# Kernel optimization log

Hardware: AMD Instinct MI355X
Metric: run time of the kernel (lower is better)

## Reference

```python
"""Hybrid decoder block with parallel head groups (Hymba-style integration).

Per layer (pre-RMSNorm everywhere, plain residual adds):
  x = x + 1/2 * SwiGLU_1(RMSNorm(x))                      # macaron half-step FFN
  h = RMSNorm(x); p = h @ W_in                            # one combined input projection
     p -> [u_A | v_A | z_B]
     A: chunked causal gMLP spatial gating  u * (W_s v + b), 8 heads, chunks of 128
     B: multi-scale causal pooling mixer, 4 channel groups, windows 2/4/8/16
  x = x + concat(A, B) @ W_out                            # one output projection
  x = x + 1/2 * SwiGLU_2(RMSNorm(x))                      # macaron half-step FFN
Final RMSNorm.

Inputs: x (BATCH, SEQ, D_MODEL) float32, per-layer params stacked on a leading DEPTH axis.
Output: (BATCH, SEQ, D_MODEL).
"""
import jax, jax.numpy as jnp
from jax import lax

D_MODEL = 1024
BATCH = 8
SEQ = 4096
DEPTH = 1

D_FF = 2816
D_MIX = D_MODEL
A_WIDTH = D_MIX // 2
A_HEADS = 8
A_HEAD_DIM = A_WIDTH // A_HEADS
CHUNK = 128
B_WIDTH = D_MIX - A_WIDTH
POOL_WINDOWS = (2, 4, 8, 16)
B_GROUPS = len(POOL_WINDOWS)
B_GROUP_DIM = B_WIDTH // B_GROUPS
IN_COLS = 2 * A_WIDTH + B_WIDTH
EPS = 1e-6


def rmsnorm(x, g):
    xf = x.astype(jnp.float32)
    r = lax.rsqrt(jnp.mean(xf * xf, axis=-1, keepdims=True) + EPS)
    return (xf * r).astype(x.dtype) * g


def swiglu(h, w_gate, w_up, w_down):
    return (jax.nn.silu(h @ w_gate) * (h @ w_up)) @ w_down


def gmlp_mixer(u, v, v_gain, w_s, b_s):
    bsz, seq, _ = u.shape
    u = jax.nn.gelu(u)
    v = jax.nn.gelu(v).reshape(bsz, seq, A_HEADS, A_HEAD_DIM)
    v = rmsnorm(v, v_gain.reshape(A_HEADS, A_HEAD_DIM))
    v = v.reshape(bsz, seq // CHUNK, CHUNK, A_HEADS, A_HEAD_DIM)
    causal = jnp.tril(jnp.ones((CHUNK, CHUNK), dtype=bool))
    w = jnp.where(causal[None], w_s, jnp.zeros_like(w_s))
    v = jnp.einsum('hts,bnshd->bnthd', w, v) + b_s.T[None, None, :, :, None]
    return u * v.reshape(bsz, seq, A_WIDTH)


def pool_mixer(z, w_pool, scale):
    bsz, seq, _ = z.shape
    zf = z.astype(jnp.float32)
    cs = jnp.concatenate([jnp.zeros((bsz, 1, B_WIDTH), jnp.float32),
                          jnp.cumsum(zf, axis=1)], axis=1)
    pos = jnp.arange(1, seq + 1, dtype=jnp.int32)
    outs = []
    for g, win in enumerate(POOL_WINDOWS):
        sl = slice(g * B_GROUP_DIM, (g + 1) * B_GROUP_DIM)
        c = cs[..., sl]
        upper = c[:, 1:]
        lower = jnp.concatenate([jnp.zeros((bsz, win - 1, B_GROUP_DIM), jnp.float32),
                                 c[:, :seq - win + 1]], axis=1)
        count = jnp.minimum(pos, win).astype(jnp.float32)[None, :, None]
        d = ((upper - lower) / count - zf[..., sl]).astype(z.dtype)
        outs.append(d @ w_pool[g])
    return jnp.concatenate(outs, axis=-1) * scale


def setup_inputs(seed: int = 0) -> dict:
    key = jax.random.key(seed)
    ks = jax.random.split(key, 20)
    f32 = jnp.float32
    L = DEPTH

    def nrm(k, shape, s):
        return jax.random.normal(k, shape, f32) * s

    def gain(k, shape):
        return 1.0 + 0.05 * jax.random.normal(k, shape, f32)

    return {
        "x": jax.random.normal(ks[0], (BATCH, SEQ, D_MODEL), f32),
        "ffn1_norm": gain(ks[1], (L, D_MODEL)),
        "ffn1_w_gate": nrm(ks[2], (L, D_MODEL, D_FF), D_MODEL ** -0.5),
        "ffn1_w_up": nrm(ks[3], (L, D_MODEL, D_FF), D_MODEL ** -0.5),
        "ffn1_w_down": nrm(ks[4], (L, D_FF, D_MODEL), D_FF ** -0.5),
        "mix_norm": gain(ks[5], (L, D_MODEL)),
        "w_in": nrm(ks[6], (L, D_MODEL, IN_COLS), D_MODEL ** -0.5),
        "gmlp_v_norm": gain(ks[7], (L, A_WIDTH)),
        "gmlp_w_s": nrm(ks[8], (L, A_HEADS, CHUNK, CHUNK), 0.5 * CHUNK ** -0.5),
        "gmlp_b_s": 1.0 + 0.1 * jax.random.normal(ks[9], (L, A_HEADS, CHUNK), f32),
        "pool_w": nrm(ks[10], (L, B_GROUPS, B_GROUP_DIM, B_GROUP_DIM), B_GROUP_DIM ** -0.5),
        "pool_scale": gain(ks[11], (L, B_WIDTH)),
        "w_out": nrm(ks[12], (L, D_MIX, D_MODEL), D_MIX ** -0.5),
        "ffn2_norm": gain(ks[13], (L, D_MODEL)),
        "ffn2_w_gate": nrm(ks[14], (L, D_MODEL, D_FF), D_MODEL ** -0.5),
        "ffn2_w_up": nrm(ks[15], (L, D_MODEL, D_FF), D_MODEL ** -0.5),
        "ffn2_w_down": nrm(ks[16], (L, D_FF, D_MODEL), D_FF ** -0.5),
        "final_norm": gain(ks[17], (D_MODEL,)),
    }


def reference(x, ffn1_norm, ffn1_w_gate, ffn1_w_up, ffn1_w_down, mix_norm, w_in,
              gmlp_v_norm, gmlp_w_s, gmlp_b_s, pool_w, pool_scale, w_out,
              ffn2_norm, ffn2_w_gate, ffn2_w_up, ffn2_w_down, final_norm):
    for l in range(DEPTH):
        x = x + 0.5 * swiglu(rmsnorm(x, ffn1_norm[l]), ffn1_w_gate[l], ffn1_w_up[l], ffn1_w_down[l])
        p = rmsnorm(x, mix_norm[l]) @ w_in[l]
        u_a = p[..., :A_WIDTH]
        v_a = p[..., A_WIDTH:2 * A_WIDTH]
        z_b = p[..., 2 * A_WIDTH:]
        y_a = gmlp_mixer(u_a, v_a, gmlp_v_norm[l], gmlp_w_s[l], gmlp_b_s[l])
        y_b = pool_mixer(z_b, pool_w[l], pool_scale[l])
        x = x + jnp.concatenate([y_a, y_b], axis=-1) @ w_out[l]
        x = x + 0.5 * swiglu(rmsnorm(x, ffn2_norm[l]), ffn2_w_gate[l], ffn2_w_up[l], ffn2_w_down[l])
    return rmsnorm(x, final_norm)
```

## Files before the change

kernel.hip:

```cpp
#include <hip/hip_runtime.h>
#include <hip/hip_cooperative_groups.h>
#include <cstdio>
#include <cstdint>
namespace cg = cooperative_groups;
#ifndef PHM
#define PHM 0x1ff
#endif
#ifndef PROBE_REP
#define PROBE_REP -1
#endif
#ifndef MK_LAUNCHES
#define MK_LAUNCHES 1
#endif
namespace pg8 {
#define PG8_LAS __attribute__((address_space(3)))
typedef unsigned short bf16_t;
typedef short bf16x8 __attribute__((ext_vector_type(8)));
typedef float f32x4 __attribute__((ext_vector_type(4)));
typedef unsigned u32x4 __attribute__((ext_vector_type(4)));
constexpr int BM = 256, BK = 64, HALF = 128, HTB = HALF * BK * 2  , STAGE_BYTES = 8 * HTB, NXCD = 8, WGM = 8;

__host__ __device__ __forceinline__ int lds_byte(int r, int c) { const int st = (r >> 4) * 2 + (c >> 5), rr = r & 15, cc = c & 31, ob = rr * 64 + cc * 2; return st * 1024 + (ob ^ (((ob >> 9) & 1) << 5)); }
__host__ __device__ __forceinline__ void stage_rc(int b, int& R, int& C) { const int st = b / 1024, sb = b % 1024, swz = sb ^ (((sb >> 9) & 1) << 5); R = (st >> 1) * 16 + swz / 64; C = (st & 1) * 32 + (swz % 64) / 2; }
__host__ __device__ __forceinline__ int perm32(int rho) { const int n = rho >> 4, i = rho & 15; return 8 * (i >> 2) + 4 * n + (i & 3); }

struct Unit { int pm, pn; };
struct Gemm { const bf16_t* A; const bf16_t* Bt; int M, N, K; };

struct StaticOrder {
    int nM, nN, nwg, G, c;
    __host__ __device__ void init(int M, int N, int G_, int c_) { nM = M / BM; nN = N / BM; nwg = nM * nN; G = G_; c = c_; }
    __host__ __device__ bool next(int i, Unit& u) const {
        const long L = (long)i * G + c; if (L >= nwg) return false;
        int wgid = (int)L; { const int q = nwg / NXCD, r = nwg % NXCD, xcd = wgid % NXCD, off = wgid / NXCD; wgid = (xcd < r ? xcd * (q + 1) : r * (q + 1) + (xcd - r) * q) + off; }
        const int nig = WGM * nN, gid = wgid / nig, fm = gid * WGM, gsz = (nM - fm) < WGM ? (nM - fm) : WGM;
        u.pm = fm + ((wgid % nig) % gsz); u.pn = (wgid % nig) / gsz; return true;
    }
    __device__ __forceinline__ void a_ready(const Unit&) const {}
    __device__ __forceinline__ void done(const Unit&) const {}
};
__device__ __forceinline__ unsigned cvt_pk_bf16(float lo, float hi) { unsigned r; asm volatile("v_cvt_pk_bf16_f32 %0, %1, %2" : "=v"(r) : "v"(lo), "v"(hi)); return r; }
template <class Epi, class Sched, bool ALIGN_EPI = false, bool SP2 = false>
__device__ __forceinline__ void gemm_phase(PG8_LAS unsigned char* lds, const Gemm g, const Sched& S, const Epi& E, const int tid) {
    const int wid = __builtin_amdgcn_readfirstlane(tid >> 6), lane = tid & 63, wr = wid >> 2, wc = wid & 3, fr = lane & 15, fq = lane >> 4;
    const int K = g.K, nt = K / BK;
    unsigned voffA[2], voffB[2];
#pragma unroll
    for (int i = 0; i < 2; ++i) { int R, C; stage_rc(tid * 16 + i * 8192, R, C); const int Rb = Epi::PERM ? ((R & ~31) + perm32(R & 31)) : R;
        voffA[i] = (unsigned)(R * K + C) * 2u; voffB[i] = (unsigned)(Rb * K + C) * 2u; }
    const size_t kstep = (size_t)(BK * 2);
    const size_t hstep = (size_t)HALF * K * 2;
    const size_t tstep = 2 * hstep;
    const unsigned ldsw = (unsigned)wid * 1024u;
    const int aoff = lds_byte(wr * 64 + fr, fq * 8), boff = lds_byte(wc * 32 + fr, fq * 8);
#define PG8_SA(b, h) (((b) * 2 + (h)) * HTB)
#define PG8_SB(b, h) ((4 + (b) * 2 + (h)) * HTB)
#define PG8_STAGE(bufoff, gbase, voff) do { _Pragma("unroll") for (int _i = 0; _i < 2; ++_i) \
        __builtin_amdgcn_global_load_lds((const unsigned*)((const char*)(gbase) + (voff)[_i]), (PG8_LAS unsigned*)(lds + (bufoff) + ldsw + _i * 8192), 16, 0, 0); } while (0)
#define PG8_LDA(dst, b, h) do { _Pragma("unroll") for (int m = 0; m < 4; ++m) _Pragma("unroll") for (int k = 0; k < 2; ++k) dst[m][k] = *(const PG8_LAS bf16x8*)(lds + PG8_SA(b, h) + aoff + m * 2048 + k * 1024); } while (0)
#define PG8_LDB(dst, b, h) do { _Pragma("unroll") for (int n = 0; n < 2; ++n) _Pragma("unroll") for (int k = 0; k < 2; ++k) dst[n][k] = *(const PG8_LAS bf16x8*)(lds + PG8_SB(b, h) + boff + n * 2048 + k * 1024); } while (0)
#define PG8_MMA(ai, bj, At, Bt) do { __builtin_amdgcn_s_setprio(1); _Pragma("unroll") for (int m = 0; m < 4; ++m) _Pragma("unroll") for (int n = 0; n < 2; ++n) _Pragma("unroll") for (int k = 0; k < 2; ++k) \
        acc[ai][bj][m][n] = __builtin_amdgcn_mfma_f32_16x16x32_bf16(Bt[n][k], At[m][k], acc[ai][bj][m][n], 0, 0, 0); __builtin_amdgcn_s_setprio(0); } while (0)
#define PG8_WAIT_V(n) asm volatile("s_waitcnt vmcnt(" #n ")" ::: "memory")
#define PG8_WAIT_L(n) asm volatile("s_waitcnt lgkmcnt(" #n ")" ::: "memory")
#define PG8_BAR __builtin_amdgcn_s_barrier()
#define PG8_SCHED __builtin_amdgcn_sched_barrier(0)
    Unit cur, nxt; int ui = 0;
    if (!S.next(0, cur)) return;
    f32x4 acc[2][2][4][2];
#pragma unroll
    for (int a = 0; a < 2; ++a)
#pragma unroll
        for (int b = 0; b < 2; ++b)
#pragma unroll
            for (int m = 0; m < 4; ++m)
#pragma unroll
                for (int n = 0; n < 2; ++n) acc[a][b][m][n] = (f32x4){0.f, 0.f, 0.f, 0.f};
    bf16x8 At[4][2], B0[2][2], B1[2][2];
    const char* cA = (const char*)g.A + (size_t)cur.pm * tstep; const char* cB = (const char*)g.Bt + (size_t)cur.pn * tstep;
    S.a_ready(cur);
    if constexpr (SP2) {
        PG8_STAGE(PG8_SB(0, 0), cB, voffB); PG8_STAGE(PG8_SB(0, 1), cB + hstep, voffB); PG8_STAGE(PG8_SA(0, 0), cA, voffA); PG8_STAGE(PG8_SA(0, 1), cA + hstep, voffA);
        if (wr == 1) PG8_BAR;
        PG8_WAIT_V(2); PG8_BAR;
        PG8_STAGE(PG8_SB(1, 0), cB + kstep, voffB); PG8_STAGE(PG8_SA(1, 0), cA + kstep, voffA); PG8_STAGE(PG8_SB(1, 1), cB + hstep + kstep, voffB);
        PG8_WAIT_V(6); PG8_BAR;
    } else {
        PG8_STAGE(PG8_SB(0, 0), cB, voffB); PG8_STAGE(PG8_SA(0, 0), cA, voffA); PG8_STAGE(PG8_SB(0, 1), cB + hstep, voffB); PG8_STAGE(PG8_SA(0, 1), cA + hstep, voffA);
        if (wr == 1) PG8_BAR;
        PG8_WAIT_V(4); PG8_BAR;
        PG8_STAGE(PG8_SB(1, 0), cB + kstep, voffB); PG8_STAGE(PG8_SA(1, 0), cA + kstep, voffA); PG8_STAGE(PG8_SB(1, 1), cB + hstep + kstep, voffB);
        PG8_WAIT_V(6); PG8_BAR;
    }
    for (;;) {
        const bool has_next = S.next(ui + 1, nxt);
        const char* nA = has_next ? (const char*)g.A + (size_t)nxt.pm * tstep : cA; const char* nB = has_next ? (const char*)g.Bt + (size_t)nxt.pn * tstep : cB;
        for (int t = 0; t < nt; t += 2) {
            const bool last = (t == nt - 2);
            const char* a1 = cA + (size_t)(t + 1) * kstep;
            const char* a2 = last ? nA : cA + (size_t)(t + 2) * kstep; const char* b2 = last ? nB : cB + (size_t)(t + 2) * kstep;
            const char* a3 = a2 + kstep; const char* b3 = b2 + kstep;
            if (last && has_next) S.a_ready(nxt);
            if constexpr (SP2) {
            PG8_LDB(B0, 0, 0); PG8_LDB(B1, 0, 1); PG8_SCHED; PG8_LDA(At, 0, 0); PG8_STAGE(PG8_SA(1, 1), a1 + hstep, voffA);
            PG8_WAIT_V(8); PG8_WAIT_L(0); PG8_BAR; PG8_MMA(0, 0, At, B0); PG8_MMA(0, 1, At, B1); PG8_BAR; PG8_SCHED;
            PG8_LDA(At, 0, 1); PG8_STAGE(PG8_SB(0, 0), b2, voffB); PG8_STAGE(PG8_SB(0, 1), b2 + hstep, voffB); PG8_STAGE(PG8_SA(0, 0), a2, voffA);
            PG8_WAIT_V(8); PG8_WAIT_L(0); PG8_BAR; PG8_MMA(1, 0, At, B0); PG8_MMA(1, 1, At, B1); PG8_BAR; PG8_SCHED;
            PG8_LDB(B0, 1, 0); PG8_LDB(B1, 1, 1); PG8_SCHED; PG8_LDA(At, 1, 0); PG8_STAGE(PG8_SA(0, 1), a2 + hstep, voffA);
            PG8_WAIT_V(8); PG8_WAIT_L(0); PG8_BAR; PG8_MMA(0, 0, At, B0); PG8_MMA(0, 1, At, B1); PG8_BAR; PG8_SCHED;
            PG8_LDA(At, 1, 1); PG8_STAGE(PG8_SB(1, 0), b3, voffB); PG8_STAGE(PG8_SB(1, 1), b3 + hstep, voffB); PG8_STAGE(PG8_SA(1, 0), a3, voffA);
            PG8_WAIT_V(8); PG8_WAIT_L(0); PG8_BAR; PG8_MMA(1, 0, At, B0); PG8_MMA(1, 1, At, B1); PG8_BAR; PG8_SCHED;
            } else {
            PG8_LDB(B0, 0, 0); PG8_SCHED; PG8_LDA(At, 0, 0); PG8_STAGE(PG8_SA(1, 1), a1 + hstep, voffA);
            PG8_WAIT_L(8); PG8_BAR; PG8_WAIT_L(0); PG8_MMA(0, 0, At, B0); PG8_BAR; PG8_SCHED;
            PG8_LDB(B1, 0, 1); PG8_STAGE(PG8_SB(0, 0), b2, voffB);
            PG8_BAR; PG8_WAIT_L(0); PG8_MMA(0, 1, At, B1); PG8_BAR;
            PG8_LDA(At, 0, 1); PG8_STAGE(PG8_SA(0, 0), a2, voffA);
            PG8_BAR; PG8_WAIT_L(0); PG8_MMA(1, 0, At, B0); PG8_BAR; PG8_SCHED;
            PG8_STAGE(PG8_SB(0, 1), b2 + hstep, voffB);
            PG8_WAIT_V(6); PG8_BAR; PG8_MMA(1, 1, At, B1); PG8_BAR;
            PG8_LDB(B0, 1, 0); PG8_SCHED; PG8_LDA(At, 1, 0); PG8_STAGE(PG8_SA(0, 1), a2 + hstep, voffA);
            PG8_WAIT_L(8); PG8_BAR; PG8_WAIT_L(0); PG8_MMA(0, 0, At, B0); PG8_BAR; PG8_SCHED;
            PG8_LDB(B1, 1, 1); PG8_STAGE(PG8_SB(1, 0), b3, voffB);
            PG8_BAR; PG8_WAIT_L(0); PG8_MMA(0, 1, At, B1); PG8_BAR;
            PG8_LDA(At, 1, 1); PG8_STAGE(PG8_SA(1, 0), a3, voffA);
            PG8_BAR; PG8_WAIT_L(0); PG8_MMA(1, 0, At, B0); PG8_BAR; PG8_SCHED;
            PG8_STAGE(PG8_SB(1, 1), b3 + hstep, voffB);
            PG8_WAIT_V(6); PG8_BAR; PG8_MMA(1, 1, At, B1); PG8_BAR;
            }
        }
        if constexpr (ALIGN_EPI) { if (wr == 0) PG8_BAR; }
        if constexpr (!Epi::AFTER_DRAIN) { E(acc, cur, wr, wc, fr, fq); S.done(cur); }
        if (!has_next) break;
#pragma unroll
        for (int a = 0; a < 2; ++a)
#pragma unroll
            for (int b = 0; b < 2; ++b)
#pragma unroll
                for (int m = 0; m < 4; ++m)
#pragma unroll
                    for (int n = 0; n < 2; ++n) acc[a][b][m][n] = (f32x4){0.f, 0.f, 0.f, 0.f};
        cur = nxt; cA = nA; cB = nB; ++ui;
        if constexpr (ALIGN_EPI) { if (wr == 1) PG8_BAR; }
    }
    PG8_WAIT_V(0);
    if constexpr (!ALIGN_EPI) { if (wr == 0) PG8_BAR; }
    PG8_BAR;
    if constexpr (Epi::AFTER_DRAIN) { E.fused(acc, cur, wr, wc, fr, fq, lds, wid, lane); S.done(cur); }
#undef PG8_SA
#undef PG8_SB
#undef PG8_STAGE
#undef PG8_LDA
#undef PG8_LDB
#undef PG8_MMA
#undef PG8_WAIT_V
#undef PG8_WAIT_L
#undef PG8_BAR
#undef PG8_SCHED
}
}

namespace mk {
using pg8::bf16_t; using pg8::f32x4; using pg8::u32x4; using pg8::bf16x8; using pg8::Unit;
#define LAS __attribute__((address_space(3)))
typedef unsigned u32x2 __attribute__((ext_vector_type(2)));
constexpr int M = 32768, D = 1024, FF = 2816, NIN = 1536, AW = 512, SEQ = 4096;
constexpr float EPS = 1e-6f;
constexpr int LDS_BYTES = 147456;
constexpr size_t MiB = 1u << 20;
constexpr size_t WS_W1A = 0 * MiB, WS_W1D = 11 * MiB, WS_W2A = 17 * MiB, WS_W2D = 28 * MiB, WS_WIN = 34 * MiB, WS_WOUT = 37 * MiB, WS_WM = 39 * MiB, WS_SS = 40 * MiB,
                 WS_XB = 42 * MiB, WS_ACT = 106 * MiB, WS_U = WS_ACT, WS_V = WS_ACT + 32 * MiB, WS_Z = WS_ACT + 64 * MiB, WS_Y = WS_ACT + 96 * MiB, WS_END = 282 * MiB;

__device__ __forceinline__ float silu_f(float g) { return g * __builtin_amdgcn_rcpf(1.0f + __builtin_amdgcn_exp2f(-1.4426950409f * g)); }
__device__ __forceinline__ float gelu_f(float v) { const float w = v + 0.044715f * v * v * v; return v * __builtin_amdgcn_rcpf(1.0f + __builtin_amdgcn_exp2f(-2.3022081981f * w)); }
__device__ __forceinline__ float bf_lo(unsigned w) { return __uint_as_float(w << 16); }
__device__ __forceinline__ float bf_hi(unsigned w) { return __uint_as_float(w & 0xffff0000u); }
__device__ __forceinline__ u32x4 pack8(const f32x4 a, const f32x4 b) { u32x4 w; w.x = pg8::cvt_pk_bf16(a[0], a[1]); w.y = pg8::cvt_pk_bf16(a[2], a[3]); w.z = pg8::cvt_pk_bf16(b[0], b[1]); w.w = pg8::cvt_pk_bf16(b[2], b[3]); return w; }
__device__ __forceinline__ float row_rstd(const float* ss, int row) { return __builtin_amdgcn_rsqf(ss[row] * (1.0f / 1024.0f) + EPS); }
constexpr size_t SS_STRIDE = 32768;

struct EpiSwiglu {
    static constexpr bool PERM = true, AFTER_DRAIN = false;
    bf16_t* O; const float* ss;
    __device__ __forceinline__ void operator()(const f32x4 (&acc)[2][2][4][2], const Unit& u, int wr, int wc, int fr, int fq) const {
        const int row0 = u.pm * 256 + wr * 64 + fr, col0 = u.pn * 128 + wc * 32 + 8 * fq;
        float r[2][4];
#pragma unroll
        for (int ai = 0; ai < 2; ++ai)
#pragma unroll
            for (int m = 0; m < 4; ++m) r[ai][m] = row_rstd(ss, row0 + ai * 128 + m * 16);
#pragma unroll
        for (int ai = 0; ai < 2; ++ai)
#pragma unroll
            for (int m = 0; m < 4; ++m) {
                const float rr = r[ai][m];
                f32x4 o0, o1;
#pragma unroll
                for (int e = 0; e < 4; ++e) { o0[e] = silu_f(acc[ai][0][m][0][e] * rr) * (acc[ai][1][m][0][e] * rr); o1[e] = silu_f(acc[ai][0][m][1][e] * rr) * (acc[ai][1][m][1][e] * rr); }
                *(u32x4*)(O + (size_t)(row0 + ai * 128 + m * 16) * FF + col0) = pack8(o0, o1);
            }
    }
};
struct EpiRes {
    static constexpr bool PERM = true, AFTER_DRAIN = false;
    const float* base; float* out; bf16_t* xb; float* ss; float alpha;
    __device__ __forceinline__ void operator()(const f32x4 (&acc)[2][2][4][2], const Unit& u, int wr, int wc, int fr, int fq) const {
        const unsigned off0 = (unsigned)(u.pm * 256 + wr * 64 + fr) * (unsigned)D + (unsigned)(u.pn * 256 + wc * 32 + 8 * fq);
        const unsigned sso = (unsigned)(u.pm * 256 + wr * 64 + fr);
#pragma unroll
        for (int ai = 0; ai < 2; ++ai)
#pragma unroll
            for (int m = 0; m < 4; ++m) {
                float sq = 0.f;
#pragma unroll
                for (int bj = 0; bj < 2; ++bj) {
                    const unsigned off = off0 + (unsigned)((ai * 128 + m * 16) * D + bj * 128);
                    const f32x4 b0 = *(const f32x4*)(base + off), b1 = *(const f32x4*)(base + off + 4);
                    const f32x4 v0 = b0 + acc[ai][bj][m][0] * alpha, v1 = b1 + acc[ai][bj][m][1] * alpha;
                    *(f32x4*)(out + off) = v0; *(f32x4*)(out + off + 4) = v1;
                    if (xb) *(u32x4*)(xb + off) = pack8(v0, v1);
                    sq += (v0[0] * v0[0] + v0[1] * v0[1]) + (v0[2] * v0[2] + v0[3] * v0[3]) + (v1[0] * v1[0] + v1[1] * v1[1]) + (v1[2] * v1[2] + v1[3] * v1[3]);
                }
                sq += __shfl_xor(sq, 16); sq += __shfl_xor(sq, 32);
                if (fq == 0) __hip_atomic_fetch_add(ss + sso + (unsigned)(ai * 128 + m * 16), sq, __ATOMIC_RELAXED, __HIP_MEMORY_SCOPE_AGENT);
                asm volatile("" ::: "memory");
            }
    }
};
struct EpiWin {
    static constexpr bool PERM = true, AFTER_DRAIN = false;
    bf16_t *U, *V, *Z; const float* ss;
    __device__ __forceinline__ void operator()(const f32x4 (&acc)[2][2][4][2], const Unit& u, int wr, int wc, int fr, int fq) const {
        const int row0 = u.pm * 256 + wr * 64 + fr;
        float r[2][4];
#pragma unroll
        for (int ai = 0; ai < 2; ++ai)
#pragma unroll
            for (int m = 0; m < 4; ++m) r[ai][m] = row_rstd(ss, row0 + ai * 128 + m * 16);
        if (u.pn < 2) {
            const int col0 = u.pn * 256 + wc * 32 + 8 * fq;
#pragma unroll
            for (int ai = 0; ai < 2; ++ai)
#pragma unroll
                for (int m = 0; m < 4; ++m) { const float rr = r[ai][m]; bf16_t* rowp = U + (size_t)(row0 + ai * 128 + m * 16) * AW + col0;
#pragma unroll
                    for (int bj = 0; bj < 2; ++bj) { f32x4 o0, o1;
#pragma unroll
                        for (int e = 0; e < 4; ++e) { o0[e] = gelu_f(acc[ai][bj][m][0][e] * rr); o1[e] = gelu_f(acc[ai][bj][m][1][e] * rr); }
                        *(u32x4*)(rowp + bj * 128) = pack8(o0, o1); } }
        } else if (u.pn < 4) {
            const int colb = 64 * ((u.pn - 2) * 4 + wc) + 8 * fq;
#pragma unroll
            for (int ai = 0; ai < 2; ++ai)
#pragma unroll
                for (int m = 0; m < 4; ++m) { const float rr = r[ai][m]; f32x4 g[2][2]; float sq = 0.f;
#pragma unroll
                    for (int bj = 0; bj < 2; ++bj)
#pragma unroll
                        for (int n = 0; n < 2; ++n)
#pragma unroll
                            for (int e = 0; e < 4; ++e) { const float t = gelu_f(acc[ai][bj][m][n][e] * rr); g[bj][n][e] = t; sq += t * t; }
                    sq += __shfl_xor(sq, 16); sq += __shfl_xor(sq, 32);
                    const float hr = __builtin_amdgcn_rsqf(sq * (1.0f / 64.0f) + EPS);
                    bf16_t* rowp = V + (size_t)(row0 + ai * 128 + m * 16) * AW + colb;
#pragma unroll
                    for (int bj = 0; bj < 2; ++bj) *(u32x4*)(rowp + 32 * bj) = pack8(g[bj][0] * hr, g[bj][1] * hr); }
        } else {
            const int col0 = (u.pn - 4) * 256 + wc * 32 + 8 * fq;
#pragma unroll
            for (int ai = 0; ai < 2; ++ai)
#pragma unroll
                for (int m = 0; m < 4; ++m) { const float rr = r[ai][m]; bf16_t* rowp = Z + (size_t)(row0 + ai * 128 + m * 16) * AW + col0;
#pragma unroll
                    for (int bj = 0; bj < 2; ++bj) *(u32x4*)(rowp + bj * 128) = pack8(acc[ai][bj][m][0] * rr, acc[ai][bj][m][1] * rr); }
        }
    }
};

__device__ __forceinline__ float wave_sum(float v) {
#pragma unroll
    for (int o = 1; o < 64; o <<= 1) v += __shfl_xor(v, o);
    return v;
}
__device__ __forceinline__ void p0_transpose_item(const float* src, int ld, int Kd, int k0, int scol0, bf16_t* dst, int drow0, const float* gk, LAS float* scr, int lane) {
    float tv[32];
#pragma unroll
    for (int i = 0; i < 32; ++i) { const int kk = 2 * i + (lane >> 5); tv[i] = src[(size_t)(k0 + kk) * ld + scol0 + (lane & 31)]; }
    if (gk) {
#pragma unroll
        for (int i = 0; i < 32; ++i) tv[i] *= gk[k0 + 2 * i + (lane >> 5)];
    }
#pragma unroll
    for (int i = 0; i < 32; ++i) scr[(2 * i + (lane >> 5)) * 33 + (lane & 31)] = tv[i];
    asm volatile("s_waitcnt lgkmcnt(0)" ::: "memory");
    const int c = lane & 7;
#pragma unroll
    for (int j = 0; j < 4; ++j) { const int n = (lane >> 3) + 8 * j; const LAS float* s = scr + (8 * c) * 33 + n;
        u32x4 o; o.x = pg8::cvt_pk_bf16(s[0 * 33], s[1 * 33]); o.y = pg8::cvt_pk_bf16(s[2 * 33], s[3 * 33]); o.z = pg8::cvt_pk_bf16(s[4 * 33], s[5 * 33]); o.w = pg8::cvt_pk_bf16(s[6 * 33], s[7 * 33]);
        *(u32x4*)(dst + (size_t)(drow0 + n) * Kd + k0 + 8 * c) = o; }
    asm volatile("s_waitcnt lgkmcnt(0)" ::: "memory");
}

struct Params { const float* in[18]; float* out; unsigned char* ws; int ph_lo, ph_hi; };

__device__ __forceinline__ void p0_prep(const Params& p, LAS unsigned char* lds, int tid, int wave, int lane) {
    unsigned char* ws = p.ws;
    LAS float* scr = (LAS float*)(lds + wave * 16384);
    const int gw = blockIdx.x * 8 + wave, NGW = gridDim.x * 8;
    constexpr int I_A = 16 * 176, I_D = 44 * 32, I_IN = 16 * 32, I_OUT = 16 * 32, I_ZP = 1024;
    constexpr int NITEMS = I_ZP + 2 * (I_A + I_D) + I_IN + I_OUT;
    for (int it = gw; it < NITEMS; it += NGW) {
        int r = it;
        if (r < I_ZP) {
            const int g = r >> 8, kb = (r >> 4) & 15, jb = r & 15, k = 64 * kb + lane;
            const float* __restrict__ wrow = p.in[6] + (size_t)k * NIN + 1024 + 128 * g;
            const float* __restrict__ wp = p.in[10] + (size_t)g * 16384 + 8 * jb;
            float a[8];
#pragma unroll
            for (int j = 0; j < 8; ++j) a[j] = 0.f;
#pragma unroll
            for (int b = 0; b < 4; ++b) { f32x4 w4[8];
#pragma unroll
                for (int q = 0; q < 8; ++q) w4[q] = *(const f32x4*)(wrow + 32 * b + 4 * q);
#pragma unroll
                for (int q = 0; q < 8; ++q)
#pragma unroll
                    for (int e = 0; e < 4; ++e) { const float* wpi = wp + (size_t)(32 * b + 4 * q + e) * 128;
#pragma unroll
                        for (int j = 0; j < 8; ++j) a[j] += w4[q][e] * wpi[j]; } }
            const float gm = p.in[5][k];
            bf16_t* dst = (bf16_t*)(ws + WS_WIN) + (size_t)(1024 + 128 * g + 8 * jb) * D + k;
#pragma unroll
            for (int j = 0; j < 8; ++j) dst[(size_t)j * D] = (bf16_t)(pg8::cvt_pk_bf16(a[j] * gm, 0.f) & 0xffffu);
            continue;
        }
        r -= I_ZP;
        if (r < 2 * (I_A + I_D)) {
            const int l = r >= (I_A + I_D); if (l) r -= (I_A + I_D);
            const float* nrm = l ? p.in[13] : p.in[1]; const float* wg = l ? p.in[14] : p.in[2]; const float* wu = l ? p.in[15] : p.in[3]; const float* wd = l ? p.in[16] : p.in[4];
            bf16_t* dA = (bf16_t*)(ws + (l ? WS_W2A : WS_W1A)); bf16_t* dD = (bf16_t*)(ws + (l ? WS_W2D : WS_W1D));
            if (r < I_A) { const int kb = r / 176, rb = r % 176, pn = rb >> 3, bj = (rb >> 2) & 1, c0 = (rb & 3) * 32;
                p0_transpose_item(bj ? wu : wg, FF, D, 64 * kb, 128 * pn + c0, dA, 32 * rb, nrm, scr, lane); }
            else { r -= I_A; const int kb = r / 32, rb = r % 32; p0_transpose_item(wd, D, FF, 64 * kb, 32 * rb, dD, 32 * rb, nullptr, scr, lane); }
            continue;
        }
        r -= 2 * (I_A + I_D);
        if (r < I_IN) { const int kb = r / 32, rb = r % 32; int sc;
            if (rb < 16) sc = 32 * rb; else { const int q = rb - 16, pn = q >> 3, bj = (q >> 2) & 1, wc = q & 3; sc = 512 + 64 * (4 * pn + wc) + 32 * bj; }
            p0_transpose_item(p.in[6], NIN, D, 64 * kb, sc, (bf16_t*)(ws + WS_WIN), 32 * rb, p.in[5], scr, lane); continue; }
        r -= I_IN;
        { const int kb = r / 32, rb = r % 32; p0_transpose_item(p.in[12], D, D, 64 * kb, 32 * rb, (bf16_t*)(ws + WS_WOUT), 32 * rb, nullptr, scr, lane); }
    }
    for (int e8 = blockIdx.x * 512 + tid; e8 < 8 * 128 * 128 / 8; e8 += gridDim.x * 512) {
        const int e = e8 * 8, t = (e >> 7) & 127, s0 = e & 127;
        const f32x4 a = *(const f32x4*)(p.in[8] + e), b = *(const f32x4*)(p.in[8] + e + 4); f32x4 ma, mb;
#pragma unroll
        for (int j = 0; j < 4; ++j) { ma[j] = (s0 + j <= t) ? a[j] : 0.f; mb[j] = (s0 + 4 + j <= t) ? b[j] : 0.f; }
        *(u32x4*)((bf16_t*)(ws + WS_WM) + e) = pack8(ma, mb);
    }
    bf16_t* XB = (bf16_t*)(ws + WS_XB); float* ss = (float*)(ws + WS_SS);
    for (int i = blockIdx.x * 512 + tid; i < 3 * M / 4; i += gridDim.x * 512) ((f32x4*)(ss + SS_STRIDE))[i] = (f32x4){0.f, 0.f, 0.f, 0.f};
    for (int m = gw; m < M; m += 4 * NGW) {
        f32x4 v[4][4];
#pragma unroll
        for (int q = 0; q < 4; ++q) { const int mq = (m + q * NGW < M) ? m + q * NGW : m; const f32x4* xr = (const f32x4*)(p.in[0] + (size_t)mq * D) + lane;
#pragma unroll
            for (int j = 0; j < 4; ++j) v[q][j] = __builtin_nontemporal_load(xr + 64 * j); }
#pragma unroll
        for (int q = 0; q < 4; ++q) { const int mq = m + q * NGW; if (mq < M) {
            float sq = 0.f;
#pragma unroll
            for (int j = 0; j < 4; ++j) sq += (v[q][j][0] * v[q][j][0] + v[q][j][1] * v[q][j][1]) + (v[q][j][2] * v[q][j][2] + v[q][j][3] * v[q][j][3]);
            sq = wave_sum(sq);
            u32x2* o = (u32x2*)(XB + (size_t)mq * D) + lane;
#pragma unroll
            for (int j = 0; j < 4; ++j) { u32x2 w; w.x = pg8::cvt_pk_bf16(v[q][j][0], v[q][j][1]); w.y = pg8::cvt_pk_bf16(v[q][j][2], v[q][j][3]); o[64 * j] = w; }
            if (lane == 0) ss[mq] = sq; } }
    }
}

__device__ __forceinline__ void p4_mixer(const Params& p, LAS unsigned char* lds, int tid, int wave, int lane) {
    unsigned char* ws = p.ws;
    const bf16_t* U = (const bf16_t*)(ws + WS_U); const bf16_t* V = (const bf16_t*)(ws + WS_V); const bf16_t* Z = (const bf16_t*)(ws + WS_Z); bf16_t* Y = (bf16_t*)(ws + WS_Y);
    const bf16_t* Wm = (const bf16_t*)(ws + WS_WM); const float* bs = p.in[9]; const float* pscale = p.in[11]; const float* vgain = p.in[7];
    constexpr int P = 136;
    LAS bf16_t* Vt = (LAS bf16_t*)lds;
    const int fr = lane & 15, fq = lane >> 4;
    for (int chunk = blockIdx.x; chunk < M / 128; chunk += gridDim.x) {
        const size_t R0 = (size_t)chunk * 128;
        {
            const int s = tid & 127, cq0 = tid >> 7; const bf16_t* vrow = V + (R0 + s) * AW;
#pragma unroll 4
            for (int it = 0; it < 16; ++it) { const int cq = cq0 + 4 * it; const u32x4 v = *(const u32x4*)(vrow + 8 * cq); LAS bf16_t* d = Vt + (8 * cq) * P + s;
                d[0 * P] = (bf16_t)(v.x & 0xffffu); d[1 * P] = (bf16_t)(v.x >> 16); d[2 * P] = (bf16_t)(v.y & 0xffffu); d[3 * P] = (bf16_t)(v.y >> 16);
                d[4 * P] = (bf16_t)(v.z & 0xffffu); d[5 * P] = (bf16_t)(v.z >> 16); d[6 * P] = (bf16_t)(v.w & 0xffffu); d[7 * P] = (bf16_t)(v.w >> 16); }
        }
        __syncthreads();
        for (int i = 0; i < 8; ++i) {
            const int h = i, ts = (wave + i) & 7, t = 16 * ts + fr, nks = (ts >> 1) + 1;
            f32x4 acc[4];
#pragma unroll
            for (int nb = 0; nb < 4; ++nb) acc[nb] = (f32x4){0.f, 0.f, 0.f, 0.f};
            const bf16_t* wrow = Wm + (size_t)(h * 128 + t) * 128 + 8 * fq;
            for (int ks = 0; ks < nks; ++ks) {
                const bf16x8 wf = *(const bf16x8*)(wrow + 32 * ks);
#pragma unroll
                for (int nb = 0; nb < 4; ++nb) { const bf16x8 vf = *(const LAS bf16x8*)(Vt + (64 * h + 16 * nb + fr) * P + 32 * ks + 8 * fq);
                    acc[nb] = __builtin_amdgcn_mfma_f32_16x16x32_bf16(vf, wf, acc[nb], 0, 0, 0); }
            }
            const float bias = bs[h * 128 + t]; const size_t row = R0 + t;
#pragma unroll
            for (int nb = 0; nb < 4; ++nb) { const int col = 64 * h + 16 * nb + 4 * fq; const u32x2 uu = *(const u32x2*)(U + row * AW + col); const f32x4 gn = *(const f32x4*)(vgain + col);
                u32x2 w; w.x = pg8::cvt_pk_bf16(bf_lo(uu.x) * (acc[nb][0] * gn[0] + bias), bf_hi(uu.x) * (acc[nb][1] * gn[1] + bias)); w.y = pg8::cvt_pk_bf16(bf_lo(uu.y) * (acc[nb][2] * gn[2] + bias), bf_hi(uu.y) * (acc[nb][3] * gn[3] + bias));
                *(u32x2*)(Y + row * D + col) = w; }
        }
        {
            const int cq = tid & 127, rg = tid >> 7, win = 2 << (cq >> 5);
            const int p0 = (chunk & 31) * 128 + 32 * rg; const size_t Rb = R0 + 32 * rg;
            const bf16_t* zc = Z + 4 * cq; const f32x4 sc = *(const f32x4*)(pscale + 4 * cq);
            f32x4 s = (f32x4){0.f, 0.f, 0.f, 0.f};
            for (int w = 1; w < win; ++w) if (p0 - w >= 0) { const u32x2 zz = *(const u32x2*)(zc + (Rb - w) * AW); s += (f32x4){bf_lo(zz.x), bf_hi(zz.x), bf_lo(zz.y), bf_hi(zz.y)}; }
            for (int t = 0; t < 32; ++t) {
                const int pos = p0 + t; const u32x2 zz = *(const u32x2*)(zc + (Rb + t) * AW); const f32x4 zt = (f32x4){bf_lo(zz.x), bf_hi(zz.x), bf_lo(zz.y), bf_hi(zz.y)};
                s += zt; const int cnt = (pos + 1 < win) ? pos + 1 : win; const float inv = 1.0f / (float)cnt;
                const f32x4 o = (s * inv - zt) * sc;
                u32x2 w; w.x = pg8::cvt_pk_bf16(o[0], o[1]); w.y = pg8::cvt_pk_bf16(o[2], o[3]);
                *(u32x2*)(Y + (Rb + t) * D + 512 + 4 * cq) = w;
                if (pos - win + 1 >= 0) { const u32x2 zo = *(const u32x2*)(zc + (Rb + t - win + 1) * AW); s -= (f32x4){bf_lo(zo.x), bf_hi(zo.x), bf_lo(zo.y), bf_hi(zo.y)}; }
            }
        }
        __syncthreads();
    }
}

__device__ __forceinline__ void p8_final(const Params& p, int wave, int lane) {
    const float* ss = (const float*)(p.ws + WS_SS) + 3 * SS_STRIDE; const float* g = p.in[17];
    const int gw = blockIdx.x * 8 + wave, NGW = gridDim.x * 8;
    f32x4 gv[4];
#pragma unroll
    for (int j = 0; j < 4; ++j) gv[j] = ((const f32x4*)g)[lane + 64 * j];
    for (int m = gw; m < M; m += 4 * NGW) {
        f32x4 v[4][4]; float sv[4];
#pragma unroll
        for (int q = 0; q < 4; ++q) { const int mq = (m + q * NGW < M) ? m + q * NGW : m; const f32x4* xr = (const f32x4*)(p.out + (size_t)mq * D) + lane;
#pragma unroll
            for (int j = 0; j < 4; ++j) v[q][j] = xr[64 * j];
            sv[q] = ss[mq]; }
#pragma unroll
        for (int q = 0; q < 4; ++q) { const int mq = m + q * NGW; if (mq < M) {
            const float s0 = sv[q];
            const float r0 = __builtin_amdgcn_rsqf(s0 * (1.0f / 1024.0f) + EPS);
            f32x4* xo = (f32x4*)(p.out + (size_t)mq * D) + lane;
#pragma unroll
            for (int j = 0; j < 4; ++j) __builtin_nontemporal_store(v[q][j] * r0 * gv[j], xo + 64 * j); } }
    }
}

template <int PH> __device__ __forceinline__ void run_phase(const Params& p, LAS unsigned char* lds, const int wave0) {
    int tid = wave0 * 64 + (int)__builtin_amdgcn_mbcnt_hi(~0u, __builtin_amdgcn_mbcnt_lo(~0u, 0u)); asm volatile("" : "+v"(tid));
    const int lane = tid & 63, wave = __builtin_amdgcn_readfirstlane(tid >> 6);
    unsigned char* ws = p.ws;
    bf16_t* XB = (bf16_t*)(ws + WS_XB); bf16_t* ACT = (bf16_t*)(ws + WS_ACT); float* ss = (float*)(ws + WS_SS);
    const int G = gridDim.x, c = blockIdx.x;
    if constexpr (PH == 0) p0_prep(p, lds, tid, wave, lane);
    if constexpr (PH == 1 || PH == 6) {
        pg8::Gemm g{XB, (const bf16_t*)(ws + (PH == 1 ? WS_W1A : WS_W2A)), M, 2 * FF, D}; pg8::StaticOrder S; S.init(M, 2 * FF, G, c);
        EpiSwiglu E{ACT, ss + (PH == 1 ? 0 : 2) * SS_STRIDE};
        pg8::gemm_phase<EpiSwiglu, pg8::StaticOrder, true, true>(lds, g, S, E, tid);
    }
    if constexpr (PH == 2 || PH == 7) {
        pg8::Gemm g{ACT, (const bf16_t*)(ws + (PH == 2 ? WS_W1D : WS_W2D)), M, D, FF}; pg8::StaticOrder S; S.init(M, D, G, c);
        EpiRes E{PH == 2 ? p.in[0] : p.out, p.out, PH == 2 ? XB : nullptr, ss + (PH == 2 ? 1 : 3) * SS_STRIDE, 0.5f};
        pg8::gemm_phase<EpiRes, pg8::StaticOrder, true, true>(lds, g, S, E, tid);
    }
    if constexpr (PH == 3) {
        pg8::Gemm g{XB, (const bf16_t*)(ws + WS_WIN), M, NIN, D}; pg8::StaticOrder S; S.init(M, NIN, G, c);
        EpiWin E{(bf16_t*)(ws + WS_U), (bf16_t*)(ws + WS_V), (bf16_t*)(ws + WS_Z), ss + SS_STRIDE};
        pg8::gemm_phase<EpiWin, pg8::StaticOrder, true, true>(lds, g, S, E, tid);
    }
    if constexpr (PH == 4) p4_mixer(p, lds, tid, wave, lane);
    if constexpr (PH == 5) {
        pg8::Gemm g{(const bf16_t*)(ws + WS_Y), (const bf16_t*)(ws + WS_WOUT), M, D, D}; pg8::StaticOrder S; S.init(M, D, G, c);
        EpiRes E{p.out, p.out, XB, ss + 2 * SS_STRIDE, 1.0f};
        pg8::gemm_phase<EpiRes, pg8::StaticOrder, true, true>(lds, g, S, E, tid);
    }
    if constexpr (PH == 8) p8_final(p, wave, lane);
}
__global__ void __launch_bounds__(512, 2) fwd(Params p) {
    extern __shared__ __attribute__((aligned(16))) unsigned char lds_raw[];
    LAS unsigned char* lds = (LAS unsigned char*)lds_raw;
    const int wave0 = __builtin_amdgcn_readfirstlane(threadIdx.x >> 6);
    const int lo = p.ph_lo, hi = p.ph_hi;
#define MK_PHASE(k) if (lo <= (k) && (k) < hi) { if ((PHM >> (k)) & 1) run_phase<k>(p, lds, wave0); if (PROBE_REP == (k)) { cg::this_grid().sync(); run_phase<k>(p, lds, wave0); } if ((k) + 1 < hi) cg::this_grid().sync(); }
    MK_PHASE(0) MK_PHASE(1) MK_PHASE(2) MK_PHASE(3) MK_PHASE(4) MK_PHASE(5) MK_PHASE(6) MK_PHASE(7) MK_PHASE(8)
#undef MK_PHASE
}
}

extern "C" void kernel_launch(void* const* d_in, const int* in_sizes, int n_in, void* d_out, int out_size, void* d_ws, size_t ws_size, hipStream_t stream) {
    static int grid = 0;
    if (grid == 0) {
        if (n_in != 18 || out_size != mk::M * mk::D || ws_size < mk::WS_END) { fprintf(stderr, "kernel_launch: unexpected shapes (n_in %d out %d ws %zu)\n", n_in, out_size, ws_size); grid = -1; return; }
        int dev = 0, cus = 0;
        if (hipGetDevice(&dev) != hipSuccess || hipDeviceGetAttribute(&cus, hipDeviceAttributeMultiprocessorCount, dev) != hipSuccess) { grid = -1; return; }
        if (hipFuncSetAttribute((const void*)mk::fwd, hipFuncAttributeMaxDynamicSharedMemorySize, mk::LDS_BYTES) != hipSuccess) { fprintf(stderr, "kernel_launch: hipFuncSetAttribute failed\n"); grid = -1; return; }
        grid = cus;
    }
    if (grid < 0) return;
    mk::Params p{};
    for (int i = 0; i < 18; ++i) p.in[i] = (const float*)d_in[i];
    p.out = (float*)d_out; p.ws = (unsigned char*)d_ws;
#if MK_LAUNCHES == 1
    p.ph_lo = 0; p.ph_hi = 9;
    void* args[] = {&p};
    hipError_t e = hipLaunchCooperativeKernel((const void*)mk::fwd, dim3(grid), dim3(512), args, mk::LDS_BYTES, stream);
    if (e != hipSuccess) fprintf(stderr, "cooperative launch failed: %s (grid %d)\n", hipGetErrorString(e), grid);
#else
    for (int ph = 0; ph < 9; ++ph) { p.ph_lo = ph; p.ph_hi = ph + 1; hipLaunchKernelGGL(mk::fwd, dim3(grid), dim3(512), mk::LDS_BYTES, stream, p); }
#endif
}
```

Measured before the change: 1.574 ms.

## Replace cooperative grid sync with hierarchical per-XCD barrier and restructure mixer phase

Swaps cg::this_grid().sync() between phases for a custom two-level barrier. Blocks first count in per-XCD atomic counters, then one leader per XCD joins a top-level counter, with a spin timeout. A memset before launch resets the control words. The mixer phase also batches its V-transpose loads, hoists the W, U and gain loads ahead of the MFMA loop, and splits the pooling mixer into per-window templated 8-row tasks with register windows instead of serial 32-step loops. The custom barrier adds an extra memset launch and relies on relaxed atomics plus fences for correctness.

```diff
diff --git a/kernel.hip b/kernel.hip
--- a/kernel.hip
+++ b/kernel.hip
@@ -169,7 +169,7 @@
 constexpr int LDS_BYTES = 147456;
 constexpr size_t MiB = 1u << 20;
 constexpr size_t WS_W1A = 0 * MiB, WS_W1D = 11 * MiB, WS_W2A = 17 * MiB, WS_W2D = 28 * MiB, WS_WIN = 34 * MiB, WS_WOUT = 37 * MiB, WS_WM = 39 * MiB, WS_SS = 40 * MiB,
-                 WS_XB = 42 * MiB, WS_ACT = 106 * MiB, WS_U = WS_ACT, WS_V = WS_ACT + 32 * MiB, WS_Z = WS_ACT + 64 * MiB, WS_Y = WS_ACT + 96 * MiB, WS_END = 282 * MiB;
+                 WS_CTL = 41 * MiB, CTL_BYTES = 16384, WS_XB = 42 * MiB, WS_ACT = 106 * MiB, WS_U = WS_ACT, WS_V = WS_ACT + 32 * MiB, WS_Z = WS_ACT + 64 * MiB, WS_Y = WS_ACT + 96 * MiB, WS_END = 282 * MiB;
 
 __device__ __forceinline__ float silu_f(float g) { return g * __builtin_amdgcn_rcpf(1.0f + __builtin_amdgcn_exp2f(-1.4426950409f * g)); }
 __device__ __forceinline__ float gelu_f(float v) { const float w = v + 0.044715f * v * v * v; return v * __builtin_amdgcn_rcpf(1.0f + __builtin_amdgcn_exp2f(-2.3022081981f * w)); }
@@ -379,54 +379,82 @@
     }
 }
 
+__device__ __forceinline__ f32x4 unpack4(const u32x2 z) { return (f32x4){bf_lo(z.x), bf_hi(z.x), bf_lo(z.y), bf_hi(z.y)}; }
+template <int WIN> __device__ __forceinline__ void pool_task(const bf16_t* __restrict__ zc, bf16_t* __restrict__ yc, const size_t Rt, const int pos0, const f32x4 sc) {
+    constexpr int H = WIN - 1;
+    u32x2 raw[H + 8];
+#pragma unroll
+    for (int i = 0; i < H + 8; ++i) { const bool ok = pos0 - H + i >= 0; raw[i] = *(const u32x2*)(zc + (ok ? Rt - H + i : Rt) * AW); if (!ok) raw[i] = (u32x2){0u, 0u}; }
+    f32x4 s = (f32x4){0.f, 0.f, 0.f, 0.f};
+#pragma unroll
+    for (int i = 0; i < H; ++i) s += unpack4(raw[i]);
+#pragma unroll
+    for (int t = 0; t < 8; ++t) {
+        const f32x4 zt = unpack4(raw[H + t]); s += zt;
+        const int pos = pos0 + t, cnt = (pos + 1 < WIN) ? pos + 1 : WIN; const float inv = 1.0f / (float)cnt;
+        const f32x4 o = (s * inv - zt) * sc;
+        u32x2 w; w.x = pg8::cvt_pk_bf16(o[0], o[1]); w.y = pg8::cvt_pk_bf16(o[2], o[3]);
+        *(u32x2*)(yc + (Rt + t) * D) = w;
+        s -= unpack4(raw[t]);
+    }
+}
 __device__ __forceinline__ void p4_mixer(const Params& p, LAS unsigned char* lds, int tid, int wave, int lane) {
     unsigned char* ws = p.ws;
-    const bf16_t* U = (const bf16_t*)(ws + WS_U); const bf16_t* V = (const bf16_t*)(ws + WS_V); const bf16_t* Z = (const bf16_t*)(ws + WS_Z); bf16_t* Y = (bf16_t*)(ws + WS_Y);
-    const bf16_t* Wm = (const bf16_t*)(ws + WS_WM); const float* bs = p.in[9]; const float* pscale = p.in[11]; const float* vgain = p.in[7];
+    const bf16_t* __restrict__ U = (const bf16_t*)(ws + WS_U); const bf16_t* __restrict__ V = (const bf16_t*)(ws + WS_V); const bf16_t* __restrict__ Z = (const bf16_t*)(ws + WS_Z); bf16_t* __restrict__ Y = (bf16_t*)(ws + WS_Y);
+    const bf16_t* __restrict__ Wm = (const bf16_t*)(ws + WS_WM); const float* __restrict__ bs = p.in[9]; const float* __restrict__ pscale = p.in[11]; const float* __restrict__ vgain = p.in[7];
     constexpr int P = 136;
     LAS bf16_t* Vt = (LAS bf16_t*)lds;
     const int fr = lane & 15, fq = lane >> 4;
     for (int chunk = blockIdx.x; chunk < M / 128; chunk += gridDim.x) {
         const size_t R0 = (size_t)chunk * 128;
         {
-            const int s = tid & 127, cq0 = tid >> 7; const bf16_t* vrow = V + (R0 + s) * AW;
-#pragma unroll 4
-            for (int it = 0; it < 16; ++it) { const int cq = cq0 + 4 * it; const u32x4 v = *(const u32x4*)(vrow + 8 * cq); LAS bf16_t* d = Vt + (8 * cq) * P + s;
-                d[0 * P] = (bf16_t)(v.x & 0xffffu); d[1 * P] = (bf16_t)(v.x >> 16); d[2 * P] = (bf16_t)(v.y & 0xffffu); d[3 * P] = (bf16_t)(v.y >> 16);
-                d[4 * P] = (bf16_t)(v.z & 0xffffu); d[5 * P] = (bf16_t)(v.z >> 16); d[6 * P] = (bf16_t)(v.w & 0xffffu); d[7 * P] = (bf16_t)(v.w >> 16); }
+            const int s = tid & 127, cq0 = tid >> 7; const bf16_t* vrow = V + (R0 + s) * AW + 8 * cq0; u32x4 v[16];
+#pragma unroll
+            for (int it = 0; it < 16; ++it) v[it] = *(const u32x4*)(vrow + 32 * it);
+#pragma unroll
+            for (int it = 0; it < 16; ++it) { LAS bf16_t* d = Vt + (8 * (cq0 + 4 * it)) * P + s;
+                d[0 * P] = (bf16_t)(v[it].x & 0xffffu); d[1 * P] = (bf16_t)(v[it].x >> 16); d[2 * P] = (bf16_t)(v[it].y & 0xffffu); d[3 * P] = (bf16_t)(v[it].y >> 16);
+                d[4 * P] = (bf16_t)(v[it].z & 0xffffu); d[5 * P] = (bf16_t)(v[it].z >> 16); d[6 * P] = (bf16_t)(v[it].w & 0xffffu); d[7 * P] = (bf16_t)(v[it].w >> 16); }
         }
         __syncthreads();
+#pragma unroll 2
         for (int i = 0; i < 8; ++i) {
-            const int h = i, ts = (wave + i) & 7, t = 16 * ts + fr, nks = (ts >> 1) + 1;
+            const int h = i, ts = (wave + i) & 7, t = 16 * ts + fr;
+            const size_t row = R0 + t;
+            const bf16_t* wrow = Wm + (size_t)(h * 128 + t) * 128 + 8 * fq;
+            bf16x8 wf[4];
+#pragma unroll
+            for (int ks = 0; ks < 4; ++ks) wf[ks] = *(const bf16x8*)(wrow + 32 * ks);
+            const float bias = bs[h * 128 + t];
+            u32x2 uu[4]; f32x4 gn[4];
+#pragma unroll
+            for (int nb = 0; nb < 4; ++nb) { const int col = 64 * h + 16 * nb + 4 * fq; uu[nb] = *(const u32x2*)(U + row * AW + col); gn[nb] = *(const f32x4*)(vgain + col); }
             f32x4 acc[4];
 #pragma unroll
             for (int nb = 0; nb < 4; ++nb) acc[nb] = (f32x4){0.f, 0.f, 0.f, 0.f};
-            const bf16_t* wrow = Wm + (size_t)(h * 128 + t) * 128 + 8 * fq;
-            for (int ks = 0; ks < nks; ++ks) {
-                const bf16x8 wf = *(const bf16x8*)(wrow + 32 * ks);
+            const int nks = (ts >> 1) + 1;
+#pragma unroll
+            for (int ks = 0; ks < 4; ++ks) if (ks < nks) {
 #pragma unroll
                 for (int nb = 0; nb < 4; ++nb) { const bf16x8 vf = *(const LAS bf16x8*)(Vt + (64 * h + 16 * nb + fr) * P + 32 * ks + 8 * fq);
-                    acc[nb] = __builtin_amdgcn_mfma_f32_16x16x32_bf16(vf, wf, acc[nb], 0, 0, 0); }
+                    acc[nb] = __builtin_amdgcn_mfma_f32_16x16x32_bf16(vf, wf[ks], acc[nb], 0, 0, 0); }
             }
-            const float bias = bs[h * 128 + t]; const size_t row = R0 + t;
-#pragma unroll
-            for (int nb = 0; nb < 4; ++nb) { const int col = 64 * h + 16 * nb + 4 * fq; const u32x2 uu = *(const u32x2*)(U + row * AW + col); const f32x4 gn = *(const f32x4*)(vgain + col);
-                u32x2 w; w.x = pg8::cvt_pk_bf16(bf_lo(uu.x) * (acc[nb][0] * gn[0] + bias), bf_hi(uu.x) * (acc[nb][1] * gn[1] + bias)); w.y = pg8::cvt_pk_bf16(bf_lo(uu.y) * (acc[nb][2] * gn[2] + bias), bf_hi(uu.y) * (acc[nb][3] * gn[3] + bias));
+#pragma unroll
+            for (int nb = 0; nb < 4; ++nb) { const int col = 64 * h + 16 * nb + 4 * fq;
+                u32x2 w; w.x = pg8::cvt_pk_bf16(bf_lo(uu[nb].x) * (acc[nb][0] * gn[nb][0] + bias), bf_hi(uu[nb].x) * (acc[nb][1] * gn[nb][1] + bias));
+                w.y = pg8::cvt_pk_bf16(bf_lo(uu[nb].y) * (acc[nb][2] * gn[nb][2] + bias), bf_hi(uu[nb].y) * (acc[nb][3] * gn[nb][3] + bias));
                 *(u32x2*)(Y + row * D + col) = w; }
         }
         {
-            const int cq = tid & 127, rg = tid >> 7, win = 2 << (cq >> 5);
-            const int p0 = (chunk & 31) * 128 + 32 * rg; const size_t Rb = R0 + 32 * rg;
-            const bf16_t* zc = Z + 4 * cq; const f32x4 sc = *(const f32x4*)(pscale + 4 * cq);
-            f32x4 s = (f32x4){0.f, 0.f, 0.f, 0.f};
-            for (int w = 1; w < win; ++w) if (p0 - w >= 0) { const u32x2 zz = *(const u32x2*)(zc + (Rb - w) * AW); s += (f32x4){bf_lo(zz.x), bf_hi(zz.x), bf_lo(zz.y), bf_hi(zz.y)}; }
-            for (int t = 0; t < 32; ++t) {
-                const int pos = p0 + t; const u32x2 zz = *(const u32x2*)(zc + (Rb + t) * AW); const f32x4 zt = (f32x4){bf_lo(zz.x), bf_hi(zz.x), bf_lo(zz.y), bf_hi(zz.y)};
-                s += zt; const int cnt = (pos + 1 < win) ? pos + 1 : win; const float inv = 1.0f / (float)cnt;
-                const f32x4 o = (s * inv - zt) * sc;
-                u32x2 w; w.x = pg8::cvt_pk_bf16(o[0], o[1]); w.y = pg8::cvt_pk_bf16(o[2], o[3]);
-                *(u32x2*)(Y + (Rb + t) * D + 512 + 4 * cq) = w;
-                if (pos - win + 1 >= 0) { const u32x2 zo = *(const u32x2*)(zc + (Rb + t - win + 1) * AW); s -= (f32x4){bf_lo(zo.x), bf_hi(zo.x), bf_lo(zo.y), bf_hi(zo.y)}; }
+            const int g = wave & 3, cq = 32 * g + (lane & 31), q4 = (wave >> 2) * 2 + (lane >> 5);
+            const bf16_t* zc = Z + 4 * cq; bf16_t* yc = Y + 512 + 4 * cq; const f32x4 sc = *(const f32x4*)(pscale + 4 * cq);
+            const int pb = (chunk & 31) * 128 + 32 * q4; const size_t Rb = R0 + 32 * q4;
+#pragma unroll 1
+            for (int k = 0; k < 4; ++k) {
+                if (g == 0) pool_task<2>(zc, yc, Rb + 8 * k, pb + 8 * k, sc);
+                else if (g == 1) pool_task<4>(zc, yc, Rb + 8 * k, pb + 8 * k, sc);
+                else if (g == 2) pool_task<8>(zc, yc, Rb + 8 * k, pb + 8 * k, sc);
+                else pool_task<16>(zc, yc, Rb + 8 * k, pb + 8 * k, sc);
             }
         }
         __syncthreads();
@@ -454,6 +482,74 @@
 #pragma unroll
             for (int j = 0; j < 4; ++j) __builtin_nontemporal_store(v[q][j] * r0 * gv[j], xo + 64 * j); } }
     }
+}
+
+#define XB_TMO      128
+#define XB_XCNT(j)  (256  + 64 * (j))
+#define XB_XSUB(j)  (1280 + 64 * (j))
+#define XB_XGEN(j)  (2304 + 64 * (j))
+#define XB_TOP      3328
+#define XB_TOPGEN   3392
+#define XCD_BAR_WORDS 3456
+#define XB_SPIN_CAP (1u << 18)
+
+__device__ __forceinline__ unsigned xb_ld(unsigned* p)              { return __hip_atomic_load(p, __ATOMIC_RELAXED, __HIP_MEMORY_SCOPE_AGENT); }
+__device__ __forceinline__ unsigned xb_add(unsigned* p, unsigned v) { return __hip_atomic_fetch_add(p, v, __ATOMIC_RELAXED, __HIP_MEMORY_SCOPE_AGENT); }
+__device__ __forceinline__ unsigned xb_xcc_id() { return (unsigned)__builtin_amdgcn_s_getreg((3 << 11) | 20) & 0xFu; }
+#define XB_SPIN(cond, bar) do { unsigned _sp = 0; while (cond) { __builtin_amdgcn_s_sleep(1); \
+    if ((++_sp & 255u) == 0u) { if (xb_ld(&(bar)[XB_TMO])) break; if (_sp > XB_SPIN_CAP) { atomicAdd(&(bar)[XB_TMO], 1u); break; } } } } while (0)
+
+struct XcdBarrier {
+    unsigned* bar; unsigned x;
+    volatile __attribute__((address_space(3))) unsigned* st;
+};
+
+__device__ __forceinline__ XcdBarrier xcd_barrier_post(unsigned* bar, volatile __attribute__((address_space(3))) unsigned* st) {
+    XcdBarrier b; b.bar = bar; b.x = xb_xcc_id(); b.st = st;
+    if (threadIdx.x == 0) (void)xb_add(&bar[XB_XCNT(b.x)], 1u);
+    return b;
+}
+__device__ __forceinline__ void xcd_barrier_complete(unsigned* bar, unsigned x, unsigned& nloc, unsigned& nx) {
+    const unsigned G = gridDim.x * gridDim.y * gridDim.z;
+    unsigned sum, cnt, mine, sp = 0u;
+    for (;;) {
+        sum = 0u; cnt = 0u; mine = 0u;
+#pragma unroll
+        for (unsigned j = 0; j < 16; ++j) { const unsigned c = xb_ld(&bar[XB_XCNT(j)]); sum += c; cnt += (c > 0u) ? 1u : 0u; mine = (j == x) ? c : mine; }
+        if (sum == G) break;
+        __builtin_amdgcn_s_sleep(1);
+        if ((++sp & 255u) == 0u) { if (xb_ld(&bar[XB_TMO])) break; if (sp > XB_SPIN_CAP) { atomicAdd(&bar[XB_TMO], 1u); break; } }
+    }
+    nloc = mine > 0u ? mine : 1u; nx = cnt > 0u ? cnt : 1u;
+}
+
+__device__ __forceinline__ void xcd_barrier(const XcdBarrier& b) {
+    asm volatile("s_waitcnt vmcnt(0)" ::: "memory");
+    __syncthreads();
+    if (threadIdx.x == 0) {
+        unsigned* bar = b.bar;
+        __builtin_amdgcn_s_waitcnt(0);
+        unsigned nloc = b.st[0], nx = b.st[1];
+        if (nloc == 0u) { xcd_barrier_complete(bar, b.x, nloc, nx); b.st[0] = nloc; b.st[1] = nx; }
+        const unsigned old = xb_add(&bar[XB_XSUB(b.x)], 1u);
+        const unsigned gen = old / nloc;
+        if (old + 1u == (gen + 1u) * nloc) {
+            __builtin_amdgcn_fence(__ATOMIC_RELEASE, "agent");
+            asm volatile("s_waitcnt vmcnt(0)" ::: "memory");
+            const unsigned og = xb_add(&bar[XB_TOP], 1u);
+            const unsigned tg = og / nx;
+            if (og + 1u == (tg + 1u) * nx) xb_add(&bar[XB_TOPGEN], 1u);
+            else XB_SPIN(xb_ld(&bar[XB_TOPGEN]) == tg, bar);
+            __builtin_amdgcn_fence(__ATOMIC_ACQUIRE, "agent");
+            xb_add(&bar[XB_XGEN(b.x)], 1u);
+            asm volatile("s_waitcnt vmcnt(0)" ::: "memory");
+        } else {
+            XB_SPIN(xb_ld(&bar[XB_XGEN(b.x)]) == gen, bar);
+            __builtin_amdgcn_fence(__ATOMIC_ACQUIRE, "agent");
+            asm volatile("s_waitcnt vmcnt(0)" ::: "memory");
+        }
+    }
+    __syncthreads();
 }
 
 template <int PH> __device__ __forceinline__ void run_phase(const Params& p, LAS unsigned char* lds, const int wave0) {
@@ -491,8 +587,16 @@
     LAS unsigned char* lds = (LAS unsigned char*)lds_raw;
     const int wave0 = __builtin_amdgcn_readfirstlane(threadIdx.x >> 6);
     const int lo = p.ph_lo, hi = p.ph_hi;
-#define MK_PHASE(k) if (lo <= (k) && (k) < hi) { if ((PHM >> (k)) & 1) run_phase<k>(p, lds, wave0); if (PROBE_REP == (k)) { cg::this_grid().sync(); run_phase<k>(p, lds, wave0); } if ((k) + 1 < hi) cg::this_grid().sync(); }
+    volatile LAS unsigned* st = (volatile LAS unsigned*)(lds + LDS_BYTES - 64);
+    if (threadIdx.x < 2) st[threadIdx.x] = 0u;
+    __syncthreads();
+    XcdBarrier bar; bar.bar = (unsigned*)(p.ws + WS_CTL); bar.x = 0; bar.st = st;
+    const bool use_cg = hi > 9;
+    if (hi - lo > 1 && !use_cg) bar = xcd_barrier_post((unsigned*)(p.ws + WS_CTL), st);
+#define MK_SEAM() do { if (use_cg) cg::this_grid().sync(); else xcd_barrier(bar); } while (0)
+#define MK_PHASE(k) if (lo <= (k) && (k) < hi) { if ((PHM >> (k)) & 1) run_phase<k>(p, lds, wave0); if (PROBE_REP == (k)) { MK_SEAM(); run_phase<k>(p, lds, wave0); } if ((k) + 1 < hi) MK_SEAM(); }
     MK_PHASE(0) MK_PHASE(1) MK_PHASE(2) MK_PHASE(3) MK_PHASE(4) MK_PHASE(5) MK_PHASE(6) MK_PHASE(7) MK_PHASE(8)
+#undef MK_SEAM
 #undef MK_PHASE
 }
 }
@@ -511,6 +615,7 @@
     for (int i = 0; i < 18; ++i) p.in[i] = (const float*)d_in[i];
     p.out = (float*)d_out; p.ws = (unsigned char*)d_ws;
 #if MK_LAUNCHES == 1
+    if (hipMemsetAsync((char*)d_ws + mk::WS_CTL, 0, mk::CTL_BYTES, stream) != hipSuccess) { fprintf(stderr, "kernel_launch: memset of the barrier words failed\n"); return; }
     p.ph_lo = 0; p.ph_hi = 9;
     void* args[] = {&p};
     hipError_t e = hipLaunchCooperativeKernel((const void*)mk::fwd, dim3(grid), dim3(512), args, mk::LDS_BYTES, stream);
```

Measured after the change: 1.377 ms. 12.5% less time.
